# Kernel optimization log

Measured on AMD Instinct MI355X. Metric: run time of the kernel, lower is better.

Reference implementation:

```python
"""Hybrid decoder block (DEPTH layers): parallel MLA + differential-attention branches, Griffin-style gated merge.

Inputs:
  x         (BATCH, SEQ, D_MODEL) float32   residual stream
  c         (BATCH, D_MODEL) float32        per-sequence conditioning vector
  positions (BATCH, SEQ) int32              token positions (rotary for MLA, ALiBi for diff-attn)
  per-layer weights stacked on a leading DEPTH axis.
Output:
  (BATCH, SEQ, D_MODEL) float32

Per layer:
  shift, scale, gate = c @ W_ada + b_ada
  h = RMSNorm_pre(x) * (1 + scale) + shift
  p = h @ W_in   (single combined projection; columns split among MLA q / kv-latent / rope-key,
                  diff-attn q / k / v, the two SiLU gate paths and the two merge gates)
  A = MLA(p) * silu(gate_A) @ W_oA ; B = DiffAttn(p) * silu(gate_B) @ W_oB
  y = (sigmoid(g_A) * A + sigmoid(g_B) * B) @ W_out
  x = x + gate * RMSNorm_post(y)
"""
import math
import jax, jax.numpy as jnp
from jax import lax

D_MODEL = 2048
BATCH = 2
SEQ = 4096
DEPTH = 1

MLA_HEADS = 8
MLA_NOPE = 128
MLA_ROPE = 64
MLA_V = 128
KV_RANK = 512
ROPE_THETA = 10000.0
MLA_WIDTH = MLA_HEADS * MLA_V

DIFF_HEADS = 8
DIFF_QK = 64
DIFF_V = 2 * DIFF_QK
DIFF_WIDTH = DIFF_HEADS * DIFF_V

Q_BLOCK = 128
EPS = 1e-6
NEG_INF = -1e30

SPLITS = (
    MLA_HEADS * (MLA_NOPE + MLA_ROPE),
    KV_RANK,
    MLA_ROPE,
    DIFF_HEADS * 2 * DIFF_QK,
    DIFF_HEADS * 2 * DIFF_QK,
    DIFF_WIDTH,
    MLA_WIDTH,
    DIFF_WIDTH,
    D_MODEL,
    D_MODEL,
)
IN_WIDTH = sum(SPLITS)


def rms_norm(x, g):
    xf = x.astype(jnp.float32)
    y = xf * lax.rsqrt(jnp.mean(xf * xf, axis=-1, keepdims=True) + EPS)
    return (y * g.astype(jnp.float32)).astype(x.dtype)


def rope(x, pos):
    half = x.shape[-1] // 2
    inv = ROPE_THETA ** (-jnp.arange(half, dtype=jnp.float32) / half)
    ang = pos.astype(jnp.float32)[..., None] * inv
    cos = jnp.cos(ang)[:, :, None, :]
    sin = jnp.sin(ang)[:, :, None, :]
    x1 = x[..., :half].astype(jnp.float32)
    x2 = x[..., half:].astype(jnp.float32)
    out = jnp.concatenate([x1 * cos - x2 * sin, x2 * cos + x1 * sin], axis=-1)
    return out.astype(x.dtype)


def mla_attention(q_nope, q_rope, k_nope, k_rope, v):
    B, S, H, dv = v.shape
    scale = (MLA_NOPE + MLA_ROPE) ** -0.5
    k_idx = jnp.arange(S)

    def block(i):
        start = i * Q_BLOCK
        qn = lax.dynamic_slice_in_dim(q_nope, start, Q_BLOCK, axis=1)
        qr = lax.dynamic_slice_in_dim(q_rope, start, Q_BLOCK, axis=1)
        s = (jnp.einsum('bqhd,bkhd->bhqk', qn, k_nope).astype(jnp.float32)
             + jnp.einsum('bqhd,bkd->bhqk', qr, k_rope).astype(jnp.float32)) * scale
        q_idx = start + jnp.arange(Q_BLOCK)
        causal = k_idx[None, :] <= q_idx[:, None]
        s = jnp.where(causal[None, None], s, NEG_INF)
        p = jax.nn.softmax(s, axis=-1)
        return jnp.einsum('bhqk,bkhd->bqhd', p.astype(v.dtype), v)

    out = lax.map(block, jnp.arange(S // Q_BLOCK))
    return out.transpose(1, 0, 2, 3, 4).reshape(B, S, H, dv)


def diff_attention(q, k, v, pos, lam):
    B, S, H, dv = v.shape
    scale = DIFF_QK ** -0.5
    slopes = 2.0 ** (-8.0 * jnp.arange(1, H + 1, dtype=jnp.float32) / H)
    posf = pos.astype(jnp.float32)
    k_idx = jnp.arange(S)

    def block(i):
        start = i * Q_BLOCK
        qb = lax.dynamic_slice_in_dim(q, start, Q_BLOCK, axis=1)
        pq = lax.dynamic_slice_in_dim(posf, start, Q_BLOCK, axis=1)
        s = jnp.einsum('bqhcd,bkhcd->bchqk', qb, k).astype(jnp.float32) * scale
        dist = jnp.abs(pq[:, :, None] - posf[:, None, :])
        s = s - slopes[None, None, :, None, None] * dist[:, None, None]
        q_idx = start + jnp.arange(Q_BLOCK)
        causal = k_idx[None, :] <= q_idx[:, None]
        s = jnp.where(causal[None, None, None], s, NEG_INF)
        p = jax.nn.softmax(s, axis=-1)
        a = p[:, 0] - lam * p[:, 1]
        return jnp.einsum('bhqk,bkhd->bqhd', a.astype(v.dtype), v)

    out = lax.map(block, jnp.arange(S // Q_BLOCK))
    return out.transpose(1, 0, 2, 3, 4).reshape(B, S, H, dv)


def setup_inputs(seed: int = 0) -> dict:
    key = jax.random.key(seed)
    ks = jax.random.split(key, 20)
    f32 = jnp.float32

    def w(k, shape, fan_in, mult=1.0):
        return jax.random.normal(k, shape, f32) * (mult * fan_in ** -0.5)

    def gain(k, shape):
        return 1.0 + 0.02 * jax.random.normal(k, shape, f32)

    x = jax.random.normal(ks[0], (BATCH, SEQ, D_MODEL), f32)
    c = jax.random.normal(ks[1], (BATCH, D_MODEL), f32)
    positions = jnp.broadcast_to(jnp.arange(SEQ, dtype=jnp.int32)[None, :], (BATCH, SEQ))
    return {
        "x": x,
        "c": c,
        "positions": positions,
        "w_ada": w(ks[2], (DEPTH, D_MODEL, 3 * D_MODEL), D_MODEL, 0.2),
        "b_ada": 0.01 * jax.random.normal(ks[3], (DEPTH, 3 * D_MODEL), f32),
        "g_pre": gain(ks[4], (DEPTH, D_MODEL)),
        "w_in": w(ks[5], (DEPTH, D_MODEL, IN_WIDTH), D_MODEL),
        "g_kv": gain(ks[6], (DEPTH, KV_RANK)),
        "w_ukv": w(ks[7], (DEPTH, KV_RANK, MLA_HEADS * (MLA_NOPE + MLA_V)), KV_RANK),
        "lambda_q1": 0.1 * jax.random.normal(ks[8], (DEPTH, DIFF_QK), f32),
        "lambda_k1": 0.1 * jax.random.normal(ks[9], (DEPTH, DIFF_QK), f32),
        "lambda_q2": 0.1 * jax.random.normal(ks[10], (DEPTH, DIFF_QK), f32),
        "lambda_k2": 0.1 * jax.random.normal(ks[11], (DEPTH, DIFF_QK), f32),
        "g_subln": gain(ks[12], (DEPTH, DIFF_V)),
        "w_o_mla": w(ks[13], (DEPTH, MLA_WIDTH, D_MODEL), MLA_WIDTH),
        "w_o_diff": w(ks[14], (DEPTH, DIFF_WIDTH, D_MODEL), DIFF_WIDTH),
        "w_out": w(ks[15], (DEPTH, D_MODEL, D_MODEL), D_MODEL),
        "g_post": gain(ks[16], (DEPTH, D_MODEL)),
    }


def reference(x, c, positions, w_ada, b_ada, g_pre, w_in, g_kv, w_ukv,
              lambda_q1, lambda_k1, lambda_q2, lambda_k2, g_subln,
              w_o_mla, w_o_diff, w_out, g_post):
    B, S, _ = x.shape
    split_points = []
    acc = 0
    for n in SPLITS[:-1]:
        acc += n
        split_points.append(acc)

    for l in range(DEPTH):
        lambda_init = 0.8 - 0.6 * math.exp(-0.3 * l)

        ada = c @ w_ada[l] + b_ada[l]
        shift, scale, gate = jnp.split(ada, 3, axis=-1)
        h = rms_norm(x, g_pre[l]) * (1.0 + scale[:, None]) + shift[:, None]

        proj = h @ w_in[l]
        (q_mla, c_kv, k_rope, q_diff, k_diff, v_diff,
         gate_mla, gate_diff, mg_mla, mg_diff) = jnp.split(proj, split_points, axis=-1)

        q_mla = q_mla.reshape(B, S, MLA_HEADS, MLA_NOPE + MLA_ROPE)
        q_nope = q_mla[..., :MLA_NOPE]
        q_rope = rope(q_mla[..., MLA_NOPE:], positions)
        kv = rms_norm(c_kv, g_kv[l]) @ w_ukv[l]
        kv = kv.reshape(B, S, MLA_HEADS, MLA_NOPE + MLA_V)
        k_nope = kv[..., :MLA_NOPE]
        v_mla = kv[..., MLA_NOPE:]
        k_rope = rope(k_rope[:, :, None, :], positions)[:, :, 0]
        o_mla = mla_attention(q_nope, q_rope, k_nope, k_rope, v_mla).reshape(B, S, MLA_WIDTH)
        y_mla = (o_mla * jax.nn.silu(gate_mla)) @ w_o_mla[l]

        lam = (jnp.exp(jnp.sum(lambda_q1[l].astype(jnp.float32) * lambda_k1[l].astype(jnp.float32)))
               - jnp.exp(jnp.sum(lambda_q2[l].astype(jnp.float32) * lambda_k2[l].astype(jnp.float32)))
               + lambda_init)
        qd = q_diff.reshape(B, S, DIFF_HEADS, 2, DIFF_QK)
        kd = k_diff.reshape(B, S, DIFF_HEADS, 2, DIFF_QK)
        vd = v_diff.reshape(B, S, DIFF_HEADS, DIFF_V)
        o_diff = diff_attention(qd, kd, vd, positions, lam)
        o_diff = (rms_norm(o_diff, g_subln[l]) * (1.0 - lambda_init)).reshape(B, S, DIFF_WIDTH)
        y_diff = (o_diff * jax.nn.silu(gate_diff)) @ w_o_diff[l]

        merged = jax.nn.sigmoid(mg_mla) * y_mla + jax.nn.sigmoid(mg_diff) * y_diff
        y = merged @ w_out[l]

        x = x + gate[:, None] * rms_norm(y, g_post[l])
    return x
```

## Files before the change

### kernel.hip

```cpp
#include <hip/hip_runtime.h>
#include <hip/hip_cooperative_groups.h>
#include <cstdio>
#include <cstdint>
namespace pg8 {
#define PG8_LAS __attribute__((address_space(3)))
typedef unsigned short bf16_t;
typedef short bf16x8 __attribute__((ext_vector_type(8)));
typedef float f32x4 __attribute__((ext_vector_type(4)));
typedef unsigned u32x4 __attribute__((ext_vector_type(4)));
constexpr int BM = 256, BK = 64, HALF = 128, HTB = HALF * BK * 2  , STAGE_BYTES = 8 * HTB, NXCD = 8, WGM = 8;

__host__ __device__ __forceinline__ int lds_byte(int r, int c) { const int st = (r >> 4) * 2 + (c >> 5), rr = r & 15, cc = c & 31, ob = rr * 64 + cc * 2; return st * 1024 + (ob ^ (((ob >> 9) & 1) << 5)); }
__host__ __device__ __forceinline__ void stage_rc(int b, int& R, int& C) { const int st = b / 1024, sb = b % 1024, swz = sb ^ (((sb >> 9) & 1) << 5); R = (st >> 1) * 16 + swz / 64; C = (st & 1) * 32 + (swz % 64) / 2; }
__host__ __device__ __forceinline__ int perm32(int rho) { const int n = rho >> 4, i = rho & 15; return 8 * (i >> 2) + 4 * n + (i & 3); }

struct Unit { int pm, pn; };
struct Gemm { const bf16_t* A; const bf16_t* Bt; int M, N, K; };

struct StaticOrder {
    int nM, nN, nwg, G, c;
    __host__ __device__ void init(int M, int N, int G_, int c_) { nM = M / BM; nN = N / BM; nwg = nM * nN; G = G_; c = c_; }
    __host__ __device__ bool next(int i, Unit& u) const {
        const long L = (long)i * G + c; if (L >= nwg) return false;
        int wgid = (int)L; { const int q = nwg / NXCD, r = nwg % NXCD, xcd = wgid % NXCD, off = wgid / NXCD; wgid = (xcd < r ? xcd * (q + 1) : r * (q + 1) + (xcd - r) * q) + off; }
        const int nig = WGM * nN, gid = wgid / nig, fm = gid * WGM, gsz = (nM - fm) < WGM ? (nM - fm) : WGM;
        u.pm = fm + ((wgid % nig) % gsz); u.pn = (wgid % nig) / gsz; return true;
    }
    __device__ __forceinline__ void a_ready(const Unit&) const {}
    __device__ __forceinline__ void done(const Unit&) const {}
};

__device__ __forceinline__ unsigned cvt_pk_bf16(float lo, float hi) { unsigned r; asm volatile("v_cvt_pk_bf16_f32 %0, %1, %2" : "=v"(r) : "v"(lo), "v"(hi)); return r; }
struct NoHook { static constexpr bool ON = false; static constexpr int T = 0; template <class A_> __device__ __forceinline__ void mid(A_&, const Unit&, int, int, int, int) const {} };
template <class Epi, class Sched, bool ALIGN_EPI = false, bool SP2 = false, class Hook = NoHook>
__device__ __forceinline__ void gemm_phase(PG8_LAS unsigned char* lds, const Gemm g, const Sched& S, const Epi& E, const Hook& H = Hook()) {
    int tid_ = threadIdx.x; asm volatile("" : "+v"(tid_));
    const int tid = tid_, wid = __builtin_amdgcn_readfirstlane(tid >> 6), lane = tid & 63, wr = wid >> 2, wc = wid & 3, fr = lane & 15, fq = lane >> 4;
    const int K = g.K, nt = K / BK;
    unsigned voffA[2], voffB[2];
#pragma unroll
    for (int i = 0; i < 2; ++i) { int R, C; stage_rc(tid * 16 + i * 8192, R, C); const int Rb = Epi::PERM ? ((R & ~31) + perm32(R & 31)) : R;
        voffA[i] = (unsigned)(R * K + C) * 2u; voffB[i] = (unsigned)(Rb * K + C) * 2u; }
    const size_t kstep = (size_t)(BK * 2);
    const size_t hstep = (size_t)HALF * K * 2;
    const size_t tstep = 2 * hstep;
    const unsigned ldsw = (unsigned)wid * 1024u;
    const int aoff = lds_byte(wr * 64 + fr, fq * 8), boff = lds_byte(wc * 32 + fr, fq * 8);
#define PG8_SA(b, h) (((b) * 2 + (h)) * HTB)
#define PG8_SB(b, h) ((4 + (b) * 2 + (h)) * HTB)
#define PG8_STAGE(bufoff, gbase, voff) do { _Pragma("unroll") for (int _i = 0; _i < 2; ++_i) \
        __builtin_amdgcn_global_load_lds((const unsigned*)((const char*)(gbase) + (voff)[_i]), (PG8_LAS unsigned*)(lds + (bufoff) + ldsw + _i * 8192), 16, 0, 0); } while (0)
#define PG8_LDA(dst, b, h) do { _Pragma("unroll") for (int m = 0; m < 4; ++m) _Pragma("unroll") for (int k = 0; k < 2; ++k) dst[m][k] = *(const PG8_LAS bf16x8*)(lds + PG8_SA(b, h) + aoff + m * 2048 + k * 1024); } while (0)
#define PG8_LDB(dst, b, h) do { _Pragma("unroll") for (int n = 0; n < 2; ++n) _Pragma("unroll") for (int k = 0; k < 2; ++k) dst[n][k] = *(const PG8_LAS bf16x8*)(lds + PG8_SB(b, h) + boff + n * 2048 + k * 1024); } while (0)
#define PG8_MMA(ai, bj, At, Bt) do { __builtin_amdgcn_s_setprio(1); _Pragma("unroll") for (int m = 0; m < 4; ++m) _Pragma("unroll") for (int n = 0; n < 2; ++n) _Pragma("unroll") for (int k = 0; k < 2; ++k) \
        acc[ai][bj][m][n] = __builtin_amdgcn_mfma_f32_16x16x32_bf16(Bt[n][k], At[m][k], acc[ai][bj][m][n], 0, 0, 0); __builtin_amdgcn_s_setprio(0); } while (0)
#define PG8_WAIT_V(n) asm volatile("s_waitcnt vmcnt(" #n ")" ::: "memory")
#define PG8_WAIT_L(n) asm volatile("s_waitcnt lgkmcnt(" #n ")" ::: "memory")
#define PG8_BAR __builtin_amdgcn_s_barrier()
#define PG8_SCHED __builtin_amdgcn_sched_barrier(0)
    Unit cur, nxt; int ui = 0;
    if (!S.next(0, cur)) return;
    f32x4 acc[2][2][4][2];
#pragma unroll
    for (int a = 0; a < 2; ++a)
#pragma unroll
        for (int b = 0; b < 2; ++b)
#pragma unroll
            for (int m = 0; m < 4; ++m)
#pragma unroll
                for (int n = 0; n < 2; ++n) acc[a][b][m][n] = (f32x4){0.f, 0.f, 0.f, 0.f};
    bf16x8 At[4][2], B0[2][2], B1[2][2];
    const char* cA = (const char*)g.A + (size_t)cur.pm * tstep; const char* cB = (const char*)g.Bt + (size_t)cur.pn * tstep;
    S.a_ready(cur);
    if constexpr (SP2) {
        PG8_STAGE(PG8_SB(0, 0), cB, voffB); PG8_STAGE(PG8_SB(0, 1), cB + hstep, voffB); PG8_STAGE(PG8_SA(0, 0), cA, voffA); PG8_STAGE(PG8_SA(0, 1), cA + hstep, voffA);
        if (wr == 1) PG8_BAR;
        PG8_WAIT_V(2); PG8_BAR;
        PG8_STAGE(PG8_SB(1, 0), cB + kstep, voffB); PG8_STAGE(PG8_SA(1, 0), cA + kstep, voffA); PG8_STAGE(PG8_SB(1, 1), cB + hstep + kstep, voffB);
        PG8_WAIT_V(6); PG8_BAR;
    } else {
        PG8_STAGE(PG8_SB(0, 0), cB, voffB); PG8_STAGE(PG8_SA(0, 0), cA, voffA); PG8_STAGE(PG8_SB(0, 1), cB + hstep, voffB); PG8_STAGE(PG8_SA(0, 1), cA + hstep, voffA);
        if (wr == 1) PG8_BAR;
        PG8_WAIT_V(4); PG8_BAR;
        PG8_STAGE(PG8_SB(1, 0), cB + kstep, voffB); PG8_STAGE(PG8_SA(1, 0), cA + kstep, voffA); PG8_STAGE(PG8_SB(1, 1), cB + hstep + kstep, voffB);
        PG8_WAIT_V(6); PG8_BAR;
    }
    for (;;) {
        const bool has_next = S.next(ui + 1, nxt);
        const char* nA = has_next ? (const char*)g.A + (size_t)nxt.pm * tstep : cA; const char* nB = has_next ? (const char*)g.Bt + (size_t)nxt.pn * tstep : cB;
        for (int t = 0; t < nt; t += 2) {
            const bool last = (t == nt - 2);
            const char* a1 = cA + (size_t)(t + 1) * kstep;
            const char* a2 = last ? nA : cA + (size_t)(t + 2) * kstep; const char* b2 = last ? nB : cB + (size_t)(t + 2) * kstep;
            const char* a3 = a2 + kstep; const char* b3 = b2 + kstep;
            if (last && has_next) S.a_ready(nxt);
            if constexpr (Hook::ON) { if (t == Hook::T) H.mid(acc, cur, wr, wc, fr, fq); }
            if constexpr (SP2) {
            PG8_LDB(B0, 0, 0); PG8_LDB(B1, 0, 1); PG8_SCHED; PG8_LDA(At, 0, 0); PG8_STAGE(PG8_SA(1, 1), a1 + hstep, voffA);
            PG8_WAIT_V(8); PG8_WAIT_L(0); PG8_BAR; PG8_MMA(0, 0, At, B0); PG8_MMA(0, 1, At, B1); PG8_BAR; PG8_SCHED;
            PG8_LDA(At, 0, 1); PG8_STAGE(PG8_SB(0, 0), b2, voffB); PG8_STAGE(PG8_SB(0, 1), b2 + hstep, voffB); PG8_STAGE(PG8_SA(0, 0), a2, voffA);
            PG8_WAIT_V(8); PG8_WAIT_L(0); PG8_BAR; PG8_MMA(1, 0, At, B0); PG8_MMA(1, 1, At, B1); PG8_BAR; PG8_SCHED;
            PG8_LDB(B0, 1, 0); PG8_LDB(B1, 1, 1); PG8_SCHED; PG8_LDA(At, 1, 0); PG8_STAGE(PG8_SA(0, 1), a2 + hstep, voffA);
            PG8_WAIT_V(8); PG8_WAIT_L(0); PG8_BAR; PG8_MMA(0, 0, At, B0); PG8_MMA(0, 1, At, B1); PG8_BAR; PG8_SCHED;
            PG8_LDA(At, 1, 1); PG8_STAGE(PG8_SB(1, 0), b3, voffB); PG8_STAGE(PG8_SB(1, 1), b3 + hstep, voffB); PG8_STAGE(PG8_SA(1, 0), a3, voffA);
            PG8_WAIT_V(8); PG8_WAIT_L(0); PG8_BAR; PG8_MMA(1, 0, At, B0); PG8_MMA(1, 1, At, B1); PG8_BAR; PG8_SCHED;
            } else {
            PG8_LDB(B0, 0, 0); PG8_SCHED; PG8_LDA(At, 0, 0); PG8_STAGE(PG8_SA(1, 1), a1 + hstep, voffA);
            PG8_WAIT_L(8); PG8_BAR; PG8_WAIT_L(0); PG8_MMA(0, 0, At, B0); PG8_BAR; PG8_SCHED;
            PG8_LDB(B1, 0, 1); PG8_STAGE(PG8_SB(0, 0), b2, voffB);
            PG8_BAR; PG8_WAIT_L(0); PG8_MMA(0, 1, At, B1); PG8_BAR;
            PG8_LDA(At, 0, 1); PG8_STAGE(PG8_SA(0, 0), a2, voffA);
            PG8_BAR; PG8_WAIT_L(0); PG8_MMA(1, 0, At, B0); PG8_BAR; PG8_SCHED;
            PG8_STAGE(PG8_SB(0, 1), b2 + hstep, voffB);
            PG8_WAIT_V(6); PG8_BAR; PG8_MMA(1, 1, At, B1); PG8_BAR;
            PG8_LDB(B0, 1, 0); PG8_SCHED; PG8_LDA(At, 1, 0); PG8_STAGE(PG8_SA(0, 1), a2 + hstep, voffA);
            PG8_WAIT_L(8); PG8_BAR; PG8_WAIT_L(0); PG8_MMA(0, 0, At, B0); PG8_BAR; PG8_SCHED;
            PG8_LDB(B1, 1, 1); PG8_STAGE(PG8_SB(1, 0), b3, voffB);
            PG8_BAR; PG8_WAIT_L(0); PG8_MMA(0, 1, At, B1); PG8_BAR;
            PG8_LDA(At, 1, 1); PG8_STAGE(PG8_SA(1, 0), a3, voffA);
            PG8_BAR; PG8_WAIT_L(0); PG8_MMA(1, 0, At, B0); PG8_BAR; PG8_SCHED;
            PG8_STAGE(PG8_SB(1, 1), b3 + hstep, voffB);
            PG8_WAIT_V(6); PG8_BAR; PG8_MMA(1, 1, At, B1); PG8_BAR;
            }
        }
        if constexpr (ALIGN_EPI) { if (wr == 0) PG8_BAR; }
        if constexpr (!Epi::AFTER_DRAIN) { E(acc, cur, wr, wc, fr, fq); S.done(cur); }
        if (!has_next) break;
#pragma unroll
        for (int a = 0; a < 2; ++a)
#pragma unroll
            for (int b = 0; b < 2; ++b)
#pragma unroll
                for (int m = 0; m < 4; ++m)
#pragma unroll
                    for (int n = 0; n < 2; ++n) acc[a][b][m][n] = (f32x4){0.f, 0.f, 0.f, 0.f};
        cur = nxt; cA = nA; cB = nB; ++ui;
        if constexpr (ALIGN_EPI) { if (wr == 1) PG8_BAR; }
    }
    PG8_WAIT_V(0);
    if constexpr (!ALIGN_EPI) { if (wr == 0) PG8_BAR; }
    PG8_BAR;
    if constexpr (Epi::AFTER_DRAIN) { E.fused(acc, cur, wr, wc, fr, fq, lds, wid, lane); S.done(cur); }
#undef PG8_SA
#undef PG8_SB
#undef PG8_STAGE
#undef PG8_LDA
#undef PG8_LDB
#undef PG8_MMA
#undef PG8_WAIT_V
#undef PG8_WAIT_L
#undef PG8_BAR
#undef PG8_SCHED
}
}

namespace cg = cooperative_groups;
#ifndef PROBE_DUP
#define PROBE_DUP -1
#endif
#ifndef PROBE_DRY
#define PROBE_DRY 0
#endif
#ifndef STATIC_PLAN
#define STATIC_PLAN 0
#endif
#define LAS __attribute__((address_space(3)))
typedef unsigned short bf16_t;
typedef short bf16x8 __attribute__((ext_vector_type(8)));
typedef short s16x4 __attribute__((ext_vector_type(4)));
typedef float f32x4 __attribute__((ext_vector_type(4)));
typedef float f32x16 __attribute__((ext_vector_type(16)));
typedef unsigned u32x4 __attribute__((ext_vector_type(4)));
typedef unsigned u32x2 __attribute__((ext_vector_type(2)));

constexpr int DM = 2048, NB = 2, SEQ = 4096, MTOK = NB * SEQ;
constexpr int INW = 11328, INWP = 11520;
constexpr float EPS = 1e-6f;
constexpr float LOG2E = 1.4426950408889634f;
constexpr float QS_MLA = 0.07216878364870322f * LOG2E;
constexpr float QS_DIF = 0.125f * LOG2E;
constexpr float LAMBDA_INIT = 0.2f;

constexpr size_t MiB = 1u << 20;
constexpr size_t WS_CTL = 0;
constexpr size_t CTL_BYTES = 1 * MiB;
constexpr size_t WS_ROPE = 2 * MiB;
constexpr size_t WS_WUKV = 4 * MiB, WS_WOM = 6 * MiB, WS_WOD = 10 * MiB, WS_WOUT = 14 * MiB, WS_WIN = 22 * MiB;
constexpr size_t WS_H = 67 * MiB;
constexpr size_t WS_QM = 99 * MiB, WS_CKV = 123 * MiB, WS_KM = 131 * MiB, WS_VM = 155 * MiB;
constexpr size_t WS_QD = 171 * MiB, WS_KD = 187 * MiB, WS_VD = 203 * MiB, WS_GM = 219 * MiB, WS_GD = 235 * MiB;
constexpr size_t WS_SM = 251 * MiB, WS_SD = 283 * MiB, WS_OA = 315 * MiB, WS_END = 347 * MiB;
constexpr size_t WS_Y = 99 * MiB;
constexpr int CTL_BAR = 32768;
constexpr int CTL_SSQC = 0, CTL_SSQY = 8192, CTL_ADA = 16384, CTL_QUEUE = 16384 + 12288;

constexpr int LDS_MAIN = 131072, LDS_MISC = 131072, LDS_BYTES = 135168;

__device__ __forceinline__ unsigned f2bf(float f) { unsigned u = __builtin_bit_cast(unsigned, f); return (u + 0x7fffu + ((u >> 16) & 1u)) >> 16; }
typedef float f32x2_t __attribute__((ext_vector_type(2))); typedef __bf16 bf16x2_t __attribute__((ext_vector_type(2)));
__device__ __forceinline__ unsigned pk2(float lo, float hi) { f32x2_t v = {lo, hi}; bf16x2_t b = __builtin_convertvector(v, bf16x2_t); return __builtin_bit_cast(unsigned, b); }
__device__ __forceinline__ float fexp2(float v) { return __builtin_amdgcn_exp2f(v); }
__device__ __forceinline__ float bf2f(unsigned short b) { return __builtin_bit_cast(float, (unsigned)b << 16); }
__device__ __forceinline__ float bflo(unsigned w) { return __builtin_bit_cast(float, w << 16); }
__device__ __forceinline__ float bfhi(unsigned w) { return __builtin_bit_cast(float, w & 0xffff0000u); }
__device__ __forceinline__ float wave_sum(float v) {
#pragma unroll
    for (int o = 1; o < 64; o <<= 1) v += __shfl_xor(v, o);
    return v;
}
__device__ __forceinline__ float fsigmoid(float v) { return __builtin_amdgcn_rcpf(1.0f + fexp2(-1.4426950408889634f * v)); }

__device__ __forceinline__ int vsrc_in(int v) {
    if (v < 1536) { const int hd = v / 192, w = v - hd * 192; if (w < 128) return v; const int r = w - 128; return hd * 192 + 128 + (r >> 1) + 32 * (r & 1); }
    if (v < 2048) return v;
    if (v < 11264) return v + 64;
    if (v < 11328) { const int r = v - 11264; return 2048 + (r >> 1) + 32 * (r & 1); }
    return -1;
}

namespace epi {
using pg8::Unit;
__device__ __forceinline__ void st8(bf16_t* p, f32x4 a, f32x4 b) {
    u32x4 w; w.x = pk2(a[0], a[1]); w.y = pk2(a[2], a[3]); w.z = pk2(b[0], b[1]); w.w = pk2(b[2], b[3]); *(u32x4*)p = w;
}
__device__ __forceinline__ void rope8(f32x4& v0, f32x4& v1, const float* rc, const float* rs) {
    const f32x4 c4 = *(const f32x4*)rc, s4 = *(const f32x4*)rs;
    f32x4 a, b;
    a[0] = v0[0] * c4[0] - v0[1] * s4[0]; a[1] = v0[1] * c4[0] + v0[0] * s4[0];
    a[2] = v0[2] * c4[1] - v0[3] * s4[1]; a[3] = v0[3] * c4[1] + v0[2] * s4[1];
    b[0] = v1[0] * c4[2] - v1[1] * s4[2]; b[1] = v1[1] * c4[2] + v1[0] * s4[2];
    b[2] = v1[2] * c4[3] - v1[3] * s4[3]; b[3] = v1[3] * c4[3] + v1[2] * s4[3];
    v0 = a; v1 = b;
}
template <int ACT> __device__ __forceinline__ void store_tile(const f32x4 (&acc)[2][2][4][2], bf16_t* dst, int ldc, int colt, int rowb, int colw, float sc) {
#pragma unroll
    for (int ai = 0; ai < 2; ++ai)
#pragma unroll
        for (int m = 0; m < 4; ++m) { bf16_t* rowp = dst + (size_t)(rowb + ai * 128 + m * 16) * ldc + colt + colw;
#pragma unroll
            for (int bj = 0; bj < 2; ++bj) { f32x4 v0 = acc[ai][bj][m][0], v1 = acc[ai][bj][m][1];
                if (ACT == 1) { v0 = v0 * sc; v1 = v1 * sc; }
                if (ACT == 2) {
#pragma unroll
                    for (int i = 0; i < 4; ++i) { v0[i] = v0[i] * fsigmoid(v0[i]); v1[i] = v1[i] * fsigmoid(v1[i]); } }
                if (ACT == 3) {
#pragma unroll
                    for (int i = 0; i < 4; ++i) { v0[i] = fsigmoid(v0[i]); v1[i] = fsigmoid(v1[i]); } }
                st8(rowp + bj * 128, v0, v1); } }
}

struct EpiProj {
    static constexpr bool PERM = true, AFTER_DRAIN = false;
    bf16_t *QM, *CKV, *QD, *KD, *VD, *GM, *GD, *SM, *SD, *KM; float* ssq; const float* rc; const float* rs;
    __device__ __forceinline__ void operator()(const f32x4 (&acc)[2][2][4][2], const Unit& u, int wr, int wc, int fr, int fq) const {
        const int pn = u.pn, rowb = u.pm * 256 + wr * 64 + fr, colw = wc * 32 + 8 * fq;
        if (pn < 6) {
#pragma unroll
            for (int bj = 0; bj < 2; ++bj) { const int col = pn * 256 + bj * 128 + colw, w = col % 192; const bool rp = w >= 128; const int i0 = (w - 128) >> 1;
#pragma unroll
                for (int ai = 0; ai < 2; ++ai)
#pragma unroll
                    for (int m = 0; m < 4; ++m) { const int row = rowb + ai * 128 + m * 16; f32x4 v0 = acc[ai][bj][m][0], v1 = acc[ai][bj][m][1];
                        if (rp) rope8(v0, v1, rc + (size_t)row * 32 + i0, rs + (size_t)row * 32 + i0);
                        v0 = v0 * QS_MLA; v1 = v1 * QS_MLA; st8(QM + (size_t)row * 1536 + col, v0, v1); } }
        } else if (pn < 8) {
            const int colt = (pn - 6) * 256;
#pragma unroll
            for (int ai = 0; ai < 2; ++ai)
#pragma unroll
                for (int m = 0; m < 4; ++m) { const int row = rowb + ai * 128 + m * 16; float s = 0.f;
#pragma unroll
                    for (int bj = 0; bj < 2; ++bj) { const f32x4 v0 = acc[ai][bj][m][0], v1 = acc[ai][bj][m][1];
                        s += (v0[0] * v0[0] + v0[1] * v0[1]) + (v0[2] * v0[2] + v0[3] * v0[3]) + (v1[0] * v1[0] + v1[1] * v1[1]) + (v1[2] * v1[2] + v1[3] * v1[3]);
                        st8(CKV + (size_t)row * 512 + colt + bj * 128 + colw, v0, v1); }
                    s += __shfl_xor(s, 16); s += __shfl_xor(s, 32);
                    if (fq == 0) atomicAdd(ssq + row, s); }
        } else if (pn < 12) store_tile<1>(acc, QD, 1024, (pn - 8) * 256, rowb, colw, QS_DIF);
        else if (pn < 16) store_tile<0>(acc, KD, 1024, (pn - 12) * 256, rowb, colw, 1.f);
        else if (pn < 20) store_tile<0>(acc, VD, 1024, (pn - 16) * 256, rowb, colw, 1.f);
        else if (pn < 24) store_tile<2>(acc, GM, 1024, (pn - 20) * 256, rowb, colw, 1.f);
        else if (pn < 28) store_tile<2>(acc, GD, 1024, (pn - 24) * 256, rowb, colw, 1.f);
        else if (pn < 36) store_tile<3>(acc, SM, 2048, (pn - 28) * 256, rowb, colw, 1.f);
        else if (pn < 44) store_tile<3>(acc, SD, 2048, (pn - 36) * 256, rowb, colw, 1.f);
        else {
            if (wc < 2) { const int i0 = colw >> 1;
#pragma unroll
                for (int ai = 0; ai < 2; ++ai)
#pragma unroll
                    for (int m = 0; m < 4; ++m) { const int row = rowb + ai * 128 + m * 16; f32x4 v0 = acc[ai][0][m][0], v1 = acc[ai][0][m][1];
                        rope8(v0, v1, rc + (size_t)row * 32 + i0, rs + (size_t)row * 32 + i0);
                        const int b = row >> 12, s = row & 4095;
#pragma unroll
                        for (int h = 0; h < 8; ++h) st8(KM + ((size_t)(b * 8 + h) * SEQ + s) * 192 + 128 + colw, v0, v1); } }
        }
    }
};
struct EpiUp {
    static constexpr bool PERM = true, AFTER_DRAIN = false;
    bf16_t *KM, *VM; const float* ssq;
    __device__ __forceinline__ void operator()(const f32x4 (&acc)[2][2][4][2], const Unit& u, int wr, int wc, int fr, int fq) const {
        const int h = u.pn, rowb = u.pm * 256 + wr * 64 + fr, colw = wc * 32 + 8 * fq;
#pragma unroll
        for (int ai = 0; ai < 2; ++ai)
#pragma unroll
            for (int m = 0; m < 4; ++m) { const int row = rowb + ai * 128 + m * 16; const float r = rsqrtf(ssq[row] * (1.0f / 512.0f) + EPS);
                const int b = row >> 12, s = row & 4095;
                st8(KM + ((size_t)(b * 8 + h) * SEQ + s) * 192 + colw, acc[ai][0][m][0] * r, acc[ai][0][m][1] * r);
                st8(VM + (size_t)row * 1024 + h * 128 + colw, acc[ai][1][m][0] * r, acc[ai][1][m][1] * r); }
    }
};
struct EpiO1 {
    static constexpr bool PERM = true, AFTER_DRAIN = false;
    bf16_t* Y; const bf16_t* S;
    __device__ __forceinline__ void operator()(const f32x4 (&acc)[2][2][4][2], const Unit& u, int wr, int wc, int fr, int fq) const {
        const int rowb = u.pm * 256 + wr * 64 + fr, colb = u.pn * 256 + wc * 32 + 8 * fq;
#pragma unroll
        for (int ai = 0; ai < 2; ++ai)
#pragma unroll
            for (int m = 0; m < 4; ++m)
#pragma unroll
                for (int bj = 0; bj < 2; ++bj) { const size_t off = (size_t)(rowb + ai * 128 + m * 16) * DM + colb + bj * 128;
                    const u32x4 g = *(const u32x4*)(S + off); f32x4 v0 = acc[ai][bj][m][0], v1 = acc[ai][bj][m][1];
                    v0[0] *= bflo(g.x); v0[1] *= bfhi(g.x); v0[2] *= bflo(g.y); v0[3] *= bfhi(g.y); v1[0] *= bflo(g.z); v1[1] *= bfhi(g.z); v1[2] *= bflo(g.w); v1[3] *= bfhi(g.w);
                    st8(Y + off, v0, v1); }
    }
};
struct EpiO2 {
    static constexpr bool PERM = true, AFTER_DRAIN = false;
    const bf16_t* Y; const bf16_t* S; bf16_t* MG;
    __device__ __forceinline__ void operator()(const f32x4 (&acc)[2][2][4][2], const Unit& u, int wr, int wc, int fr, int fq) const {
        const int rowb = u.pm * 256 + wr * 64 + fr, colb = u.pn * 256 + wc * 32 + 8 * fq;
#pragma unroll
        for (int ai = 0; ai < 2; ++ai)
#pragma unroll
            for (int m = 0; m < 4; ++m)
#pragma unroll
                for (int bj = 0; bj < 2; ++bj) { const size_t off = (size_t)(rowb + ai * 128 + m * 16) * DM + colb + bj * 128;
                    const u32x4 g = *(const u32x4*)(S + off); f32x4 v0 = acc[ai][bj][m][0], v1 = acc[ai][bj][m][1];
                    const u32x4 yy = *(const u32x4*)(Y + off); const f32x4 y0 = {bflo(yy.x), bfhi(yy.x), bflo(yy.y), bfhi(yy.y)}, y1 = {bflo(yy.z), bfhi(yy.z), bflo(yy.w), bfhi(yy.w)};
                    v0[0] = y0[0] + v0[0] * bflo(g.x); v0[1] = y0[1] + v0[1] * bfhi(g.x); v0[2] = y0[2] + v0[2] * bflo(g.y); v0[3] = y0[3] + v0[3] * bfhi(g.y);
                    v1[0] = y1[0] + v1[0] * bflo(g.z); v1[1] = y1[1] + v1[1] * bfhi(g.z); v1[2] = y1[2] + v1[2] * bflo(g.w); v1[3] = y1[3] + v1[3] * bfhi(g.w);
                    st8(MG + off, v0, v1); }
    }
};
struct HookMerge {
    static constexpr bool ON = true; static constexpr int T = 16;
    const bf16_t *SMp, *SDp;
    __device__ __forceinline__ void mid(f32x4 (&acc)[2][2][4][2], const Unit& u, int wr, int wc, int fr, int fq) const {
        int rowb = u.pm * 256 + wr * 64 + fr, colb = u.pn * 256 + wc * 32 + 8 * fq;
        asm volatile("" : "+v"(rowb), "+v"(colb));
#pragma unroll
        for (int ai = 0; ai < 2; ++ai)
#pragma unroll
            for (int m = 0; m < 4; ++m) {
#pragma unroll
                for (int bj = 0; bj < 2; ++bj) { const size_t off = (size_t)(rowb + ai * 128 + m * 16) * DM + colb + bj * 128;
                    const u32x4 a = *(const u32x4*)(SMp + off), d = *(const u32x4*)(SDp + off);
                    f32x4 r0, r1;
                    r0[0] = bflo(a.x) * __builtin_amdgcn_rcpf(bflo(d.x)); r0[1] = bfhi(a.x) * __builtin_amdgcn_rcpf(bfhi(d.x)); r0[2] = bflo(a.y) * __builtin_amdgcn_rcpf(bflo(d.y)); r0[3] = bfhi(a.y) * __builtin_amdgcn_rcpf(bfhi(d.y));
                    r1[0] = bflo(a.z) * __builtin_amdgcn_rcpf(bflo(d.z)); r1[1] = bfhi(a.z) * __builtin_amdgcn_rcpf(bfhi(d.z)); r1[2] = bflo(a.w) * __builtin_amdgcn_rcpf(bflo(d.w)); r1[3] = bfhi(a.w) * __builtin_amdgcn_rcpf(bfhi(d.w));
                    acc[ai][bj][m][0] = acc[ai][bj][m][0] * r0; acc[ai][bj][m][1] = acc[ai][bj][m][1] * r1; }
                if (m & 1) asm volatile("" ::: "memory");
            }
    }
};
struct EpiMerge {
    static constexpr bool PERM = true, AFTER_DRAIN = false;
    const bf16_t* S; bf16_t* MG;
    __device__ __forceinline__ void operator()(const f32x4 (&acc)[2][2][4][2], const Unit& u, int wr, int wc, int fr, int fq) const {
        const int rowb = u.pm * 256 + wr * 64 + fr, colb = u.pn * 256 + wc * 32 + 8 * fq;
#pragma unroll
        for (int ai = 0; ai < 2; ++ai)
#pragma unroll
            for (int m = 0; m < 4; ++m)
#pragma unroll
                for (int bj = 0; bj < 2; ++bj) { const size_t off = (size_t)(rowb + ai * 128 + m * 16) * DM + colb + bj * 128;
                    const u32x4 g = *(const u32x4*)(S + off); f32x4 v0 = acc[ai][bj][m][0], v1 = acc[ai][bj][m][1];
                    v0[0] *= bflo(g.x); v0[1] *= bfhi(g.x); v0[2] *= bflo(g.y); v0[3] *= bfhi(g.y); v1[0] *= bflo(g.z); v1[1] *= bfhi(g.z); v1[2] *= bflo(g.w); v1[3] *= bfhi(g.w);
                    st8(MG + off, v0, v1); }
    }
};
struct EpiOut {
    static constexpr bool PERM = true, AFTER_DRAIN = false;
    bf16_t* Y; float* ssq;
    __device__ __forceinline__ void operator()(const f32x4 (&acc)[2][2][4][2], const Unit& u, int wr, int wc, int fr, int fq) const {
        const int rowb = u.pm * 256 + wr * 64 + fr, colb = u.pn * 256 + wc * 32 + 8 * fq;
#pragma unroll
        for (int ai = 0; ai < 2; ++ai)
#pragma unroll
            for (int m = 0; m < 4; ++m) { const int row = rowb + ai * 128 + m * 16; float s = 0.f;
#pragma unroll
                for (int bj = 0; bj < 2; ++bj) { const size_t off = (size_t)row * DM + colb + bj * 128; const f32x4 v0 = acc[ai][bj][m][0], v1 = acc[ai][bj][m][1];
                    s += (v0[0] * v0[0] + v0[1] * v0[1]) + (v0[2] * v0[2] + v0[3] * v0[3]) + (v1[0] * v1[0] + v1[1] * v1[1]) + (v1[2] * v1[2] + v1[3] * v1[3]);
                    st8(Y + off, v0, v1); }
                s += __shfl_xor(s, 16); s += __shfl_xor(s, 32);
                if (fq == 0) atomicAdd(ssq + row, s); }
    }
};
}

namespace att {
constexpr int KBUF = 25600, VBUF = 20480, VROW = 320;
constexpr int OFF_K = 0, OFF_V = 2 * KBUF, OFF_POS = OFF_V + 2 * VBUF, OFF_WSF = OFF_POS + 512, OFF_END = OFF_WSF + 8 * 256;
static_assert(OFF_END <= LDS_MAIN, "attention LDS");
constexpr float NEG = -1e30f;
struct Ptrs { const bf16_t *QM, *KM, *VM, *QD, *KD, *VD, *GM, *GD; bf16_t *OM, *OD; const int* pos; const float* gsub; float lam; };
__device__ __forceinline__ int crow(int r, int hi) { return (r & 3) + 8 * (r >> 2) + 4 * hi; }
__device__ __forceinline__ float xmax(float v) { const unsigned u = __float_as_uint(v); auto rr = __builtin_amdgcn_permlane32_swap(u, u, false, false); return fmaxf(__uint_as_float(rr[0]), __uint_as_float(rr[1])); }
__device__ __forceinline__ float xsum(float v) { const unsigned u = __float_as_uint(v); auto rr = __builtin_amdgcn_permlane32_swap(u, u, false, false); return __uint_as_float(rr[0]) + __uint_as_float(rr[1]); }
__device__ __forceinline__ s16x4 vtr(const LAS unsigned char* p) { return __builtin_bit_cast(s16x4, __builtin_amdgcn_ds_read_tr16_b64_v4i16((LAS s16x4*)p)); }
__device__ __forceinline__ bf16x8 pack8(const f32x16& p, int s) {
    u32x4 w; w.x = pk2(p[8 * s + 0], p[8 * s + 1]); w.y = pk2(p[8 * s + 2], p[8 * s + 3]); w.z = pk2(p[8 * s + 4], p[8 * s + 5]); w.w = pk2(p[8 * s + 6], p[8 * s + 7]);
    return __builtin_bit_cast(bf16x8, w);
}

template <bool MLA, bool SAFE> __device__ __forceinline__ int attn_unit(LAS unsigned char* lds, const int b, const int h, const int qb, const Ptrs& P, const int dry) {
    constexpr int ROWS = MLA ? 256 : 128, DK = MLA ? 192 : 64, DKT = MLA ? 192 : 128, KROW = DKT * 2 + 16, CPR = DKT / 8, KCH = (64 * CPR) / 512, ND = DK / 16;
    int tid_ = threadIdx.x; asm volatile("" : "+v"(tid_));
    const int tid = tid_, lane = tid & 63, wid = __builtin_amdgcn_readfirstlane(tid >> 6), r32 = lane & 31, hi = lane >> 5;
    const int rg = MLA ? wid : (wid >> 1), c = MLA ? 0 : (wid & 1);
    const int q0 = qb * ROWS, q0w = q0 + 32 * rg, qabs = q0w + r32;
    const size_t tokb = (size_t)b * SEQ;
    const bf16_t* Kg = MLA ? P.KM + ((size_t)(b * 8 + h) * SEQ) * 192 : P.KD + tokb * 1024 + h * 128;
    constexpr int KLD = MLA ? 192 : 1024;
    const bf16_t* Vg = (MLA ? P.VM : P.VD) + tokb * 1024 + h * 128;
    bf16x8 qf[ND];
    { const bf16_t* Qg = MLA ? P.QM + (tokb + qabs) * 1536 + h * 192 : P.QD + (tokb + qabs) * 1024 + h * 128 + c * 64;
#pragma unroll
      for (int d0 = 0; d0 < ND; ++d0) qf[d0] = *(const bf16x8*)(Qg + d0 * 16 + hi * 8); }
    float posq = 0.f, slope2 = 0.f;
    if (!MLA) { posq = (float)P.pos[tokb + qabs]; slope2 = exp2f(-(float)(h + 1)) * LOG2E; }
#pragma unroll
    for (int d0 = 0; d0 < ND; ++d0) asm volatile("" : "+v"(qf[d0]));
    asm volatile("" : "+v"(posq), "+v"(slope2));
    u32x4 kreg[KCH], vreg[2]; int preg = 0;
    int krow[KCH], kch[KCH], vrow[2], vch[2];
#pragma unroll
    for (int i = 0; i < KCH; ++i) { const int idx = tid + 512 * i; krow[i] = idx / CPR; kch[i] = idx % CPR; }
#pragma unroll
    for (int i = 0; i < 2; ++i) { const int idx = tid + 512 * i; vrow[i] = idx >> 4; vch[i] = idx & 15; }
#define ATT_LOAD(j) do { const int kv0_ = 64 * (j); \
        _Pragma("unroll") for (int i = 0; i < KCH; ++i) kreg[i] = *(const u32x4*)(Kg + (size_t)(kv0_ + krow[i]) * KLD + kch[i] * 8); \
        _Pragma("unroll") for (int i = 0; i < 2; ++i) vreg[i] = *(const u32x4*)(Vg + (size_t)(kv0_ + vrow[i]) * 1024 + vch[i] * 8); \
        if (!MLA) { if (tid < 64) preg = P.pos[tokb + kv0_ + tid]; } } while (0)
#define ATT_WRITE(bf) do { \
        _Pragma("unroll") for (int i = 0; i < KCH; ++i) *(LAS u32x4*)(lds + OFF_K + (bf) * KBUF + krow[i] * KROW + kch[i] * 16) = kreg[i]; \
        _Pragma("unroll") for (int i = 0; i < 2; ++i) *(LAS u32x4*)(lds + OFF_V + (bf) * VBUF + vrow[i] * VROW + vch[i] * 16) = vreg[i]; \
        if (!MLA) { if (tid < 64) *(LAS float*)(lds + OFF_POS + (bf) * 256 + tid * 4) = (float)preg; } } while (0)

    LAS float* wsf = (LAS float*)(lds + OFF_WSF + wid * 256);
    f32x16 o[4];
#pragma unroll
    for (int d = 0; d < 4; ++d)
#pragma unroll
        for (int r = 0; r < 16; ++r) o[d][r] = 0.f;
    float mrun = NEG, lrun = 0.f;
    const int NT = (q0 + ROWS) / 64;
    const int kbase = (r32)*KROW + c * 128 + hi * 16;
    const int vbase = (4 * hi + ((lane & 15) >> 2)) * VROW + (((lane >> 4) & 1) * 16 + (lane & 3) * 4) * 2;

    ATT_LOAD(0);
    __syncthreads();
    ATT_WRITE(0);
    for (int j = 0; j < NT; ++j) {
        const int bf = j & 1;
        if (j + 1 < NT && !(dry & 4)) ATT_LOAD(j + 1);
        __syncthreads();
        const int kv0 = 64 * j;
#pragma unroll 1
        for (int kvh = 0; kvh < 2; ++kvh) {
            const int kvs = kv0 + 32 * kvh;
            if (kvs > q0w + 31 || (dry & 1) || ((dry & 8) && (wid & 4))) break;
            const LAS unsigned char* Kb = lds + OFF_K + bf * KBUF + kbase + kvh * 32 * KROW;
            bf16x8 kf[ND];
#pragma unroll
            for (int d0 = 0; d0 < ND; ++d0) kf[d0] = *(const LAS bf16x8*)(Kb + d0 * 32);
            __builtin_amdgcn_sched_barrier(0);
            f32x16 p;
#pragma unroll
            for (int r = 0; r < 16; ++r) p[r] = 0.f;
#pragma unroll
            for (int d0 = 0; d0 < ND; ++d0) p = __builtin_amdgcn_mfma_f32_32x32x16_bf16(kf[d0], qf[d0], p, 0, 0, 0);
            __builtin_amdgcn_sched_barrier(0);
            const LAS unsigned char* Vb = lds + OFF_V + bf * VBUF + vbase + kvh * 32 * VROW;
            s16x4 vlo[8], vhi[8];
#pragma unroll
            for (int s2 = 0; s2 < 2; ++s2)
#pragma unroll
                for (int db = 0; db < 4; ++db) { vlo[s2 * 4 + db] = vtr(Vb + s2 * 16 * VROW + db * 64); vhi[s2 * 4 + db] = vtr(Vb + s2 * 16 * VROW + 8 * VROW + db * 64); }
            __builtin_amdgcn_sched_barrier(0);
            if (!MLA) {
                const LAS float* pp = (const LAS float*)(lds + OFF_POS + bf * 256) + 32 * kvh + 4 * hi;
#pragma unroll
                for (int g = 0; g < 4; ++g) { const f32x4 a = *(const LAS f32x4*)(pp + 8 * g);
#pragma unroll
                    for (int i = 0; i < 4; ++i) p[4 * g + i] -= slope2 * fabsf(posq - a[i]); }
            }
            if (kvs + 31 > q0w) {
#pragma unroll
                for (int r = 0; r < 16; ++r) { if (kvs + crow(r, hi) > qabs) p[r] = NEG; }
            }
            if (SAFE) {
            float mx;
            { const float m0 = fmaxf(fmaxf(p[0], p[1]), fmaxf(p[2], p[3])), m1 = fmaxf(fmaxf(p[4], p[5]), fmaxf(p[6], p[7]));
              const float m2 = fmaxf(fmaxf(p[8], p[9]), fmaxf(p[10], p[11])), m3 = fmaxf(fmaxf(p[12], p[13]), fmaxf(p[14], p[15]));
              mx = fmaxf(fmaxf(m0, m1), fmaxf(m2, m3)); }
            mx = xmax(mx);
            const float mnew = fmaxf(mrun, mx), alpha = fexp2(mrun - mnew);
            mrun = mnew;
            float rs0 = 0.f, rs1 = 0.f, rs2 = 0.f, rs3 = 0.f;
#pragma unroll
            for (int r = 0; r < 16; r += 4) { p[r] = fexp2(p[r] - mnew); p[r + 1] = fexp2(p[r + 1] - mnew); p[r + 2] = fexp2(p[r + 2] - mnew); p[r + 3] = fexp2(p[r + 3] - mnew);
                rs0 += p[r]; rs1 += p[r + 1]; rs2 += p[r + 2]; rs3 += p[r + 3]; }
            lrun = lrun * alpha + ((rs0 + rs1) + (rs2 + rs3));
            if (__any(alpha != 1.0f)) {
                if (hi == 0) wsf[r32] = alpha;
#pragma unroll
                for (int g = 0; g < 4; ++g) { const f32x4 a4 = *(const LAS f32x4*)(wsf + 8 * g + 4 * hi);
#pragma unroll
                    for (int d = 0; d < 4; ++d)
#pragma unroll
                        for (int i = 0; i < 4; ++i) o[d][4 * g + i] *= a4[i]; }
            }
            } else {
            float rs0 = 0.f, rs1 = 0.f, rs2 = 0.f, rs3 = 0.f;
#pragma unroll
            for (int r = 0; r < 16; r += 4) { p[r] = fexp2(p[r]); p[r + 1] = fexp2(p[r + 1]); p[r + 2] = fexp2(p[r + 2]); p[r + 3] = fexp2(p[r + 3]);
                rs0 += p[r]; rs1 += p[r + 1]; rs2 += p[r + 2]; rs3 += p[r + 3]; }
            lrun += (rs0 + rs1) + (rs2 + rs3);
            }
            __builtin_amdgcn_sched_barrier(0);
#pragma unroll
            for (int s2 = 0; s2 < 2; ++s2) {
                const bf16x8 pa = pack8(p, s2);
#pragma unroll
                for (int db = 0; db < 4; ++db) {
                    const s16x4 lo = vlo[s2 * 4 + db], hh = vhi[s2 * 4 + db];
                    const bf16x8 vb = (bf16x8){lo[0], lo[1], lo[2], lo[3], hh[0], hh[1], hh[2], hh[3]};
                    o[db] = __builtin_amdgcn_mfma_f32_32x32x16_bf16(pa, vb, o[db], 0, 0, 0);
                }
            }
        }
        if (j + 1 < NT && !(dry & 4)) ATT_WRITE(bf ^ 1);
    }
#undef ATT_LOAD
#undef ATT_WRITE
    int q0e = q0w, r32e = r32, hie = hi; asm volatile("" : "+s"(q0e), "+v"(r32e), "+v"(hie));
    if (dry) { if (dry & 1) asm volatile("" :: "v"(qf[0]), "v"(qf[ND - 1])); else asm volatile("" :: "v"(o[0]), "v"(o[1]), "v"(o[2]), "v"(o[3]), "v"(lrun)); return 0; }
    float lt = xsum(lrun);
    const int bad = SAFE ? 0 : (int)__any(!(lt < 1e30f));
    if (hie == 0) wsf[32 + r32e] = 1.0f / lt;
    f32x4 li[4];
#pragma unroll
    for (int g = 0; g < 4; ++g) li[g] = *(const LAS f32x4*)(wsf + 32 + 8 * g + 4 * hie);
    constexpr int SROW = 272;
    if (MLA) {
        __syncthreads();
        LAS unsigned char* stg = lds + wid * (32 * SROW);
#pragma unroll
        for (int r = 0; r < 16; ++r)
#pragma unroll
            for (int db = 0; db < 4; ++db) *(LAS bf16_t*)(stg + crow(r, hie) * SROW + (32 * db + r32e) * 2) = (bf16_t)f2bf(o[db][r] * li[r >> 2][r & 3]);
        asm volatile("s_waitcnt lgkmcnt(0)" ::: "memory");
#pragma unroll
        for (int i = 0; i < 8; ++i) { const int idx = i * 64 + lane, row = idx >> 4, ch = idx & 15;
            const u32x4 ov = *(const LAS u32x4*)(stg + row * SROW + ch * 16);
            const size_t off = (tokb + q0e + row) * 1024 + h * 128 + ch * 8, offo = (tokb + q0e + row) * 2048 + h * 128 + ch * 8;
            const u32x4 g = *(const u32x4*)(P.GM + off);
            u32x4 w; w.x = pk2(bflo(ov.x) * bflo(g.x), bfhi(ov.x) * bfhi(g.x)); w.y = pk2(bflo(ov.y) * bflo(g.y), bfhi(ov.y) * bfhi(g.y));
            w.z = pk2(bflo(ov.z) * bflo(g.z), bfhi(ov.z) * bfhi(g.z)); w.w = pk2(bflo(ov.w) * bflo(g.w), bfhi(ov.w) * bfhi(g.w));
            *(u32x4*)(P.OM + offo) = w; }
    } else {
        LAS float* comb = (LAS float*)lds;
        __syncthreads();
        if (c == 1) {
#pragma unroll
            for (int r = 0; r < 16; ++r)
#pragma unroll
                for (int db = 0; db < 4; ++db) comb[((rg * 16 + r) * 2 + hie) * 128 + db * 32 + r32e] = o[db][r] * li[r >> 2][r & 3];
        }
        __syncthreads();
        if (c == 0) {
            float gs[4];
#pragma unroll
            for (int db = 0; db < 4; ++db) gs[db] = P.gsub[32 * db + r32e] * (1.0f - LAMBDA_INIT);
#pragma unroll
            for (int r = 0; r < 16; ++r)
#pragma unroll
                for (int db = 0; db < 4; ++db) o[db][r] = o[db][r] * li[r >> 2][r & 3] - P.lam * comb[((rg * 16 + r) * 2 + hie) * 128 + db * 32 + r32e];
            asm volatile("s_waitcnt lgkmcnt(0)" ::: "memory");
            LAS unsigned char* stg = lds + rg * 16384;
#pragma unroll
            for (int r = 0; r < 16; ++r) { float ss = 0.f;
#pragma unroll
                for (int db = 0; db < 4; ++db) ss += o[db][r] * o[db][r];
                ss += __shfl_xor(ss, 1); ss += __shfl_xor(ss, 2); ss += __shfl_xor(ss, 4); ss += __shfl_xor(ss, 8); ss += __shfl_xor(ss, 16);
                const float rstd = rsqrtf(ss * (1.0f / 128.0f) + EPS);
#pragma unroll
                for (int db = 0; db < 4; ++db) *(LAS bf16_t*)(stg + crow(r, hie) * SROW + (32 * db + r32e) * 2) = (bf16_t)f2bf(o[db][r] * rstd * gs[db]); }
            asm volatile("s_waitcnt lgkmcnt(0)" ::: "memory");
#pragma unroll
            for (int i = 0; i < 8; ++i) { const int idx = i * 64 + lane, row = idx >> 4, ch = idx & 15;
                const u32x4 ov = *(const LAS u32x4*)(stg + row * SROW + ch * 16);
                const size_t off = (tokb + q0e + row) * 1024 + h * 128 + ch * 8, offo = (tokb + q0e + row) * 2048 + 1024 + h * 128 + ch * 8;
                const u32x4 g = *(const u32x4*)(P.GD + off);
                u32x4 w; w.x = pk2(bflo(ov.x) * bflo(g.x), bfhi(ov.x) * bfhi(g.x)); w.y = pk2(bflo(ov.y) * bflo(g.y), bfhi(ov.y) * bfhi(g.y));
                w.z = pk2(bflo(ov.z) * bflo(g.z), bfhi(ov.z) * bfhi(g.z)); w.w = pk2(bflo(ov.w) * bflo(g.w), bfhi(ov.w) * bfhi(g.w));
                *(u32x4*)(P.OD + offo) = w; }
        }
    }
    return bad;
}
}

#define XB_TMO      128
#define XB_XCNT(j)  (256  + 64 * (j))
#define XB_XSUB(j)  (1280 + 64 * (j))
#define XB_XGEN(j)  (2304 + 64 * (j))
#define XB_TOP      3328
#define XB_TOPGEN   3392
#define XCD_BAR_WORDS 3456
#define XB_SPIN_CAP (1u << 18)

__device__ __forceinline__ unsigned xb_ld(unsigned* p)              { return __hip_atomic_load(p, __ATOMIC_RELAXED, __HIP_MEMORY_SCOPE_AGENT); }
__device__ __forceinline__ unsigned xb_add(unsigned* p, unsigned v) { return __hip_atomic_fetch_add(p, v, __ATOMIC_RELAXED, __HIP_MEMORY_SCOPE_AGENT); }
__device__ __forceinline__ unsigned xb_xcc_id() { return (unsigned)__builtin_amdgcn_s_getreg((3 << 11) | 20) & 0xFu; }
#define XB_SPIN(cond, bar) do { unsigned _sp = 0; while (cond) { __builtin_amdgcn_s_sleep(1); \
    if ((++_sp & 255u) == 0u) { if (xb_ld(&(bar)[XB_TMO])) break; if (_sp > XB_SPIN_CAP) { atomicAdd(&(bar)[XB_TMO], 1u); break; } } } } while (0)

struct XcdBarrier {
    unsigned* bar; unsigned x;
    volatile LAS unsigned* st;
};

__device__ __forceinline__ XcdBarrier xcd_barrier_post(unsigned* bar, volatile LAS unsigned* st) {
    XcdBarrier b; b.bar = bar; b.x = xb_xcc_id(); b.st = st;
    if (threadIdx.x == 0) (void)xb_add(&bar[XB_XCNT(b.x)], 1u);
    return b;
}
__device__ __forceinline__ void xcd_barrier_complete(unsigned* bar, unsigned x, unsigned& nloc, unsigned& nx) {
    const unsigned G = gridDim.x * gridDim.y * gridDim.z;
    unsigned sum, cnt, mine, sp = 0u;
    for (;;) {
        sum = 0u; cnt = 0u; mine = 0u;
#pragma unroll
        for (unsigned j = 0; j < 16; ++j) { const unsigned c = xb_ld(&bar[XB_XCNT(j)]); sum += c; cnt += (c > 0u) ? 1u : 0u; mine = (j == x) ? c : mine; }
        if (sum == G) break;
        __builtin_amdgcn_s_sleep(1);
        if ((++sp & 255u) == 0u) { if (xb_ld(&bar[XB_TMO])) break; if (sp > XB_SPIN_CAP) { atomicAdd(&bar[XB_TMO], 1u); break; } }
    }
    nloc = mine > 0u ? mine : 1u; nx = cnt > 0u ? cnt : 1u;
}

__device__ __forceinline__ void xcd_barrier(const XcdBarrier& b) {
    asm volatile("s_waitcnt vmcnt(0)" ::: "memory");
    __syncthreads();
    if (threadIdx.x == 0) {
        unsigned* bar = b.bar;
        __builtin_amdgcn_s_waitcnt(0);
        unsigned nloc = b.st[0], nx = b.st[1];
        if (nloc == 0u) { xcd_barrier_complete(bar, b.x, nloc, nx); b.st[0] = nloc; b.st[1] = nx; }
        const unsigned old = xb_add(&bar[XB_XSUB(b.x)], 1u);
        const unsigned gen = old / nloc;
        if (old + 1u == (gen + 1u) * nloc) {
            __builtin_amdgcn_fence(__ATOMIC_RELEASE, "agent");
            asm volatile("s_waitcnt vmcnt(0)" ::: "memory");
            const unsigned og = xb_add(&bar[XB_TOP], 1u);
            const unsigned tg = og / nx;
            if (og + 1u == (tg + 1u) * nx) xb_add(&bar[XB_TOPGEN], 1u);
            else XB_SPIN(xb_ld(&bar[XB_TOPGEN]) == tg, bar);
            __builtin_amdgcn_fence(__ATOMIC_ACQUIRE, "agent");
            xb_add(&bar[XB_XGEN(b.x)], 1u);
            asm volatile("s_waitcnt vmcnt(0)" ::: "memory");
        } else {
            XB_SPIN(xb_ld(&bar[XB_XGEN(b.x)]) == gen, bar);
            __builtin_amdgcn_fence(__ATOMIC_ACQUIRE, "agent");
            asm volatile("s_waitcnt vmcnt(0)" ::: "memory");
        }
    }
    __syncthreads();
}

struct TrDesc { const float* W; bf16_t* WT; const float* gk; int K, N, k0, n0, mode, kd; };
__device__ __forceinline__ void tr_load(const TrDesc& d, float (&vv)[32], int lane) {
// ... 253 lines not shown
```

Measured before the change: 924.3 us.

## Add fully-unmasked fast path interleaving two KV halves in attention loop

For KV tiles strictly below the query block in the non-safe, non-dry path, a new loop computes both 32-row QK halves back to back and interleaves the softmax and PV work of one half with the QK MFMAs of the other, skipping causal mask checks. The softmax step for these tiles is factored into a helper. In the remaining diagonal tiles the inner loop is unrolled by two and the scheduling barriers are kept only for the SAFE variant, which gives the compiler more freedom. The aim is more MFMA/VALU overlap and fewer branches, at the cost of higher register pressure and possible occupancy loss.

```diff
diff --git a/kernel.hip b/kernel.hip
--- a/kernel.hip
+++ b/kernel.hip
@@ -164,6 +164,12 @@
 #ifndef STATIC_PLAN
 #define STATIC_PLAN 0
 #endif
+#ifndef USE_SGB
+#define USE_SGB 0
+#endif
+#ifndef FT_SEL
+#define FT_SEL 1
+#endif
 #define LAS __attribute__((address_space(3)))
 typedef unsigned short bf16_t;
 typedef short bf16x8 __attribute__((ext_vector_type(8)));
@@ -414,6 +420,20 @@
     return __builtin_bit_cast(bf16x8, w);
 }
 
+template <bool MLA> __device__ __forceinline__ void sm_fast(f32x16& p, float& lrun, const LAS float* pp, float posq, float slope2, bf16x8& pa0, bf16x8& pa1) {
+    if (!MLA) {
+#pragma unroll
+        for (int g = 0; g < 4; ++g) { const f32x4 a = *(const LAS f32x4*)(pp + 8 * g);
+#pragma unroll
+            for (int i = 0; i < 4; ++i) p[4 * g + i] -= slope2 * fabsf(posq - a[i]); }
+    }
+    float rs0 = 0.f, rs1 = 0.f, rs2 = 0.f, rs3 = 0.f;
+#pragma unroll
+    for (int r = 0; r < 16; r += 4) { p[r] = fexp2(p[r]); p[r + 1] = fexp2(p[r + 1]); p[r + 2] = fexp2(p[r + 2]); p[r + 3] = fexp2(p[r + 3]);
+        rs0 += p[r]; rs1 += p[r + 1]; rs2 += p[r + 2]; rs3 += p[r + 3]; }
+    lrun += (rs0 + rs1) + (rs2 + rs3);
+    pa0 = pack8(p, 0); pa1 = pack8(p, 1);
+}
 template <bool MLA, bool SAFE> __device__ __forceinline__ int attn_unit(LAS unsigned char* lds, const int b, const int h, const int qb, const Ptrs& P, const int dry) {
     constexpr int ROWS = MLA ? 256 : 128, DK = MLA ? 192 : 64, DKT = MLA ? 192 : 128, KROW = DKT * 2 + 16, CPR = DKT / 8, KCH = (64 * CPR) / 512, ND = DK / 16;
     int tid_ = threadIdx.x; asm volatile("" : "+v"(tid_));
@@ -462,12 +482,71 @@
     ATT_LOAD(0);
     __syncthreads();
     ATT_WRITE(0);
-    for (int j = 0; j < NT; ++j) {
+    const int JB = (FT_SEL && !SAFE && !dry) ? (q0 >> 6) : 0;
+    for (int j = 0; j < JB; ++j) {
+        const int bf = j & 1;
+        if (j + 1 < NT) ATT_LOAD(j + 1);
+        __syncthreads();
+        {
+            constexpr int NV1 = MLA ? 4 : 19, NV2 = MLA ? 6 : 10;
+            const LAS unsigned char* KbA = lds + OFF_K + bf * KBUF + kbase;
+            const LAS unsigned char* Vb = lds + OFF_V + bf * VBUF + vbase;
+            const LAS float* pp = (const LAS float*)(lds + OFF_POS + bf * 256) + 4 * hi;
+            constexpr int KBT = 4;
+            f32x16 pA, pB;
+#pragma unroll
+            for (int r = 0; r < 16; ++r) { pA[r] = 0.f; pB[r] = 0.f; }
+#pragma unroll
+            for (int hb = 0; hb < ND / KBT; ++hb) {
+                bf16x8 kf[KBT];
+#pragma unroll
+                for (int i = 0; i < KBT; ++i) kf[i] = *(const LAS bf16x8*)(KbA + (hb * KBT + i) * 32);
+                __builtin_amdgcn_sched_barrier(0);
+#pragma unroll
+                for (int i = 0; i < KBT; ++i) pA = __builtin_amdgcn_mfma_f32_32x32x16_bf16(kf[i], qf[hb * KBT + i], pA, 0, 0, 0);
+                __builtin_amdgcn_sched_barrier(0);
+            }
+            bf16x8 paA0, paA1, paB0, paB1;
+#pragma unroll
+            for (int hb = 0; hb < ND / KBT; ++hb) {
+                bf16x8 kf[KBT];
+#pragma unroll
+                for (int i = 0; i < KBT; ++i) kf[i] = *(const LAS bf16x8*)(KbA + 32 * KROW + (hb * KBT + i) * 32);
+                if (hb + 1 < ND / KBT) __builtin_amdgcn_sched_barrier(0);
+#pragma unroll
+                for (int i = 0; i < KBT; ++i) pB = __builtin_amdgcn_mfma_f32_32x32x16_bf16(kf[i], qf[hb * KBT + i], pB, 0, 0, 0);
+            }
+            sm_fast<MLA>(pA, lrun, pp, posq, slope2, paA0, paA1);
+            __builtin_amdgcn_sched_barrier(0);
+#pragma unroll
+            for (int s2 = 0; s2 < 2; ++s2) {
+                s16x4 vlo[4], vhi[4];
+#pragma unroll
+                for (int db = 0; db < 4; ++db) { vlo[db] = vtr(Vb + s2 * 16 * VROW + db * 64); vhi[db] = vtr(Vb + s2 * 16 * VROW + 8 * VROW + db * 64); }
+#pragma unroll
+                for (int db = 0; db < 4; ++db) { const bf16x8 vb = (bf16x8){vlo[db][0], vlo[db][1], vlo[db][2], vlo[db][3], vhi[db][0], vhi[db][1], vhi[db][2], vhi[db][3]};
+                    o[db] = __builtin_amdgcn_mfma_f32_32x32x16_bf16(s2 ? paA1 : paA0, vb, o[db], 0, 0, 0); }
+            }
+            sm_fast<MLA>(pB, lrun, pp + 32, posq, slope2, paB0, paB1);
+            __builtin_amdgcn_sched_barrier(0);
+#pragma unroll
+            for (int s2 = 0; s2 < 2; ++s2) {
+                s16x4 vlo[4], vhi[4];
+#pragma unroll
+                for (int db = 0; db < 4; ++db) { vlo[db] = vtr(Vb + 32 * VROW + s2 * 16 * VROW + db * 64); vhi[db] = vtr(Vb + 32 * VROW + s2 * 16 * VROW + 8 * VROW + db * 64); }
+#pragma unroll
+                for (int db = 0; db < 4; ++db) { const bf16x8 vb = (bf16x8){vlo[db][0], vlo[db][1], vlo[db][2], vlo[db][3], vhi[db][0], vhi[db][1], vhi[db][2], vhi[db][3]};
+                    o[db] = __builtin_amdgcn_mfma_f32_32x32x16_bf16(s2 ? paB1 : paB0, vb, o[db], 0, 0, 0); }
+            }
+        }
+        if (j + 1 < NT) ATT_WRITE(bf ^ 1);
+    }
+    for (int j = JB; j < NT; ++j) {
         const int bf = j & 1;
         if (j + 1 < NT && !(dry & 4)) ATT_LOAD(j + 1);
         __syncthreads();
         const int kv0 = 64 * j;
-#pragma unroll 1
+#pragma unroll 2
         for (int kvh = 0; kvh < 2; ++kvh) {
             const int kvs = kv0 + 32 * kvh;
             if (kvs > q0w + 31 || (dry & 1) || ((dry & 8) && (wid & 4))) break;
@@ -481,14 +560,14 @@
             for (int r = 0; r < 16; ++r) p[r] = 0.f;
 #pragma unroll
             for (int d0 = 0; d0 < ND; ++d0) p = __builtin_amdgcn_mfma_f32_32x32x16_bf16(kf[d0], qf[d0], p, 0, 0, 0);
-            __builtin_amdgcn_sched_barrier(0);
+            if (SAFE) __builtin_amdgcn_sched_barrier(0);
             const LAS unsigned char* Vb = lds + OFF_V + bf * VBUF + vbase + kvh * 32 * VROW;
             s16x4 vlo[8], vhi[8];
 #pragma unroll
             for (int s2 = 0; s2 < 2; ++s2)
 #pragma unroll
                 for (int db = 0; db < 4; ++db) { vlo[s2 * 4 + db] = vtr(Vb + s2 * 16 * VROW + db * 64); vhi[s2 * 4 + db] = vtr(Vb + s2 * 16 * VROW + 8 * VROW + db * 64); }
-            __builtin_amdgcn_sched_barrier(0);
+            if (SAFE) __builtin_amdgcn_sched_barrier(0);
             if (!MLA) {
                 const LAS float* pp = (const LAS float*)(lds + OFF_POS + bf * 256) + 32 * kvh + 4 * hi;
 #pragma unroll
@@ -529,7 +608,7 @@
                 rs0 += p[r]; rs1 += p[r + 1]; rs2 += p[r + 2]; rs3 += p[r + 3]; }
             lrun += (rs0 + rs1) + (rs2 + rs3);
             }
-            __builtin_amdgcn_sched_barrier(0);
+            if (SAFE) __builtin_amdgcn_sched_barrier(0);
 #pragma unroll
             for (int s2 = 0; s2 < 2; ++s2) {
                 const bf16x8 pa = pack8(p, s2);
```

New measurement: 887.1 us. 4.0% less time.
